# Optimization experiments

Measured on AMD Instinct MI355X. Metric: run time of the kernel, lower is better.

## Reference

```python
"""One layer of a hybrid decoder trunk with parallel head groups (Hymba-style), followed by the final RMSNorm.

Inputs:
  x   (BATCH, SEQ, D_MODEL) float32  residual stream
  mem (BATCH, MEM_LEN, D_MODEL) float32  fixed memory tokens
  plus learned parameters (see setup_inputs).
Output: (BATCH, SEQ, D_MODEL).

Per layer:
  1. x += W_out( concat[ norm(dilated-window attention heads), norm(short gated conv channels) ] ),
     with both head groups cut from ONE combined input projection of rmsnorm(x).
  2. x += 4-head cross-attention from rmsnorm(x) into rmsnorm(mem).
  3. x += squared-ReLU MLP(rmsnorm(x)).
Then a final RMSNorm.
"""
import math
import jax, jax.numpy as jnp
from jax import lax

D_MODEL = 1024
BATCH = 8
SEQ = 4096
DEPTH = 1

MEM_LEN = 256
ATT_WIDTH = D_MODEL // 2
HEAD_DIM = 64
N_ATT_HEADS = ATT_WIDTH // HEAD_DIM
CONV_WIDTH = D_MODEL - ATT_WIDTH
CONV_K = 3
DILATED_PATTERNS = ((128, 1), (512, 4), (2048, 16))
N_MEM_HEADS = 4
MEM_HEAD_DIM = D_MODEL // N_MEM_HEADS
D_FF = 4 * D_MODEL
NORM_EPS = 1e-6
NEG_INF = -1e30
IN_COLS = 3 * ATT_WIDTH + 3 * CONV_WIDTH


def rms_norm(x, g):
    xf = x.astype(jnp.float32)
    y = xf * lax.rsqrt(jnp.mean(xf * xf, axis=-1, keepdims=True) + NORM_EPS)
    return (y * g.astype(jnp.float32)).astype(x.dtype)


def dilated_window_attention(q, k, v, window, dilation):
    """Causal dilated sliding-window attention, NoPE.
    q, k, v: (B, S, H, E). Query t attends to keys t - j*dilation, j = 0..window//dilation.
    Keys are gathered by stride: positions are regrouped by residue mod dilation, giving
    subsequences on which the pattern is a plain causal band of window//dilation steps,
    evaluated as banded blocks (current block + previous block).
    Returns output (B, S, H, E) and log softmax denominator (B, S, H) in float32."""
    b, s, h, e = q.shape
    steps = window // dilation
    span = steps * dilation
    s_pad = -(-s // span) * span
    nb = s_pad // span
    pad = ((0, 0), (0, s_pad - s), (0, 0), (0, 0))

    def blocks(t):
        return jnp.pad(t, pad).reshape(b, nb, steps, dilation, h, e)

    def with_prev(t):
        prev = jnp.pad(t, ((0, 0), (1, 0), (0, 0), (0, 0), (0, 0), (0, 0)))[:, :-1]
        return jnp.concatenate([prev, t], axis=2)

    qb = blocks(q)
    kk = with_prev(blocks(k))
    vv = with_prev(blocks(v))
    scale = 1.0 / math.sqrt(e)
    scores = jnp.einsum('bnqrhe,bnkrhe->bnrhqk', qb, kk).astype(jnp.float32) * scale
    i = jnp.arange(steps)[:, None]
    j = jnp.arange(2 * steps)[None, :]
    band = (j >= i) & (j <= i + steps)
    has_prev = (jnp.arange(nb) > 0)[:, None, None]
    valid = band[None] & (has_prev | (j[None] >= steps))
    scores = jnp.where(valid[None, :, None, None], scores, NEG_INF)
    lse = jax.nn.logsumexp(scores, axis=-1)
    p = jnp.exp(scores - lse[..., None]).astype(v.dtype)
    o = jnp.einsum('bnrhqk,bnkrhe->bnqrhe', p, vv)
    o = o.reshape(b, s_pad, h, e)[:, :s]
    lse = jnp.transpose(lse, (0, 1, 4, 2, 3)).reshape(b, s_pad, h)[:, :s]
    return o, lse


def short_gated_conv(bg, cg, xc, conv_w):
    """y = B * causal_depthwise_conv3(C * x); inputs (B, S, CONV_WIDTH), conv_w (CONV_K, CONV_WIDTH)."""
    u = cg * xc
    up = jnp.pad(u, ((0, 0), (CONV_K - 1, 0), (0, 0)))
    s = u.shape[1]
    conv = sum(up[:, tap:tap + s] * conv_w[tap] for tap in range(CONV_K))
    return bg * conv


def hybrid_mixer(h, w_in, conv_w, g_attn_out, g_conv_out, w_out):
    b, s, _ = h.shape
    proj = h @ w_in
    q, k, v, bg, cg, xc = jnp.split(proj, 6, axis=-1)
    q = q.reshape(b, s, N_ATT_HEADS, HEAD_DIM)
    k = k.reshape(b, s, N_ATT_HEADS, HEAD_DIM)
    v = v.reshape(b, s, N_ATT_HEADS, HEAD_DIM)
    outs, lses = [], []
    for window, dilation in DILATED_PATTERNS:
        o, lse = dilated_window_attention(q, k, v, window, dilation)
        outs.append(o)
        lses.append(lse)
    mix_w = jax.nn.softmax(jnp.stack(lses, axis=0), axis=0)
    attn = jnp.einsum('pbsh,pbshe->bshe', mix_w, jnp.stack(outs, axis=0).astype(jnp.float32))
    attn = attn.astype(h.dtype).reshape(b, s, ATT_WIDTH)
    conv = short_gated_conv(bg, cg, xc, conv_w)
    merged = jnp.concatenate([rms_norm(attn, g_attn_out), rms_norm(conv, g_conv_out)], axis=-1)
    return merged @ w_out


def memory_cross_attention(h, mem_n, w_q_mem, w_kv_mem, w_o_mem):
    b, s, _ = h.shape
    q = (h @ w_q_mem).reshape(b, s, N_MEM_HEADS, MEM_HEAD_DIM)
    kv = mem_n @ w_kv_mem
    k, v = jnp.split(kv, 2, axis=-1)
    k = k.reshape(b, MEM_LEN, N_MEM_HEADS, MEM_HEAD_DIM)
    v = v.reshape(b, MEM_LEN, N_MEM_HEADS, MEM_HEAD_DIM)
    scores = jnp.einsum('bshe,bmhe->bhsm', q, k).astype(jnp.float32) / math.sqrt(MEM_HEAD_DIM)
    p = jax.nn.softmax(scores, axis=-1).astype(v.dtype)
    o = jnp.einsum('bhsm,bmhe->bshe', p, v).reshape(b, s, D_MODEL)
    return o @ w_o_mem


def squared_relu_mlp(h, w_up, w_down):
    a = jax.nn.relu(h @ w_up)
    return (a * a) @ w_down


def setup_inputs(seed: int = 0) -> dict:
    key = jax.random.key(seed)
    ks = jax.random.split(key, 17)
    f32 = jnp.float32

    def dense(k, fan_in, shape, gain=1.0):
        return jax.random.normal(k, shape, f32) * (gain * fan_in ** -0.5)

    def gain(k, n):
        return 1.0 + 0.02 * jax.random.normal(k, (n,), f32)

    return {
        "x": jax.random.normal(ks[0], (BATCH, SEQ, D_MODEL), f32),
        "mem": jax.random.normal(ks[1], (BATCH, MEM_LEN, D_MODEL), f32),
        "g_mix": gain(ks[2], D_MODEL),
        "w_in": dense(ks[3], D_MODEL, (D_MODEL, IN_COLS)),
        "conv_w": dense(ks[4], CONV_K, (CONV_K, CONV_WIDTH)),
        "g_attn_out": gain(ks[5], ATT_WIDTH),
        "g_conv_out": gain(ks[6], CONV_WIDTH),
        "w_out": dense(ks[7], D_MODEL, (D_MODEL, D_MODEL), 0.5),
        "g_xattn": gain(ks[8], D_MODEL),
        "g_mem": gain(ks[9], D_MODEL),
        "w_q_mem": dense(ks[10], D_MODEL, (D_MODEL, D_MODEL)),
        "w_kv_mem": dense(ks[11], D_MODEL, (D_MODEL, 2 * D_MODEL)),
        "w_o_mem": dense(ks[12], D_MODEL, (D_MODEL, D_MODEL), 0.5),
        "g_mlp": gain(ks[13], D_MODEL),
        "w_up": dense(ks[14], D_MODEL, (D_MODEL, D_FF)),
        "w_down": dense(ks[15], D_FF, (D_FF, D_MODEL), 0.5),
        "g_final": gain(ks[16], D_MODEL),
    }


def reference(x, mem, g_mix, w_in, conv_w, g_attn_out, g_conv_out, w_out,
              g_xattn, g_mem, w_q_mem, w_kv_mem, w_o_mem,
              g_mlp, w_up, w_down, g_final):
    for _ in range(DEPTH):
        x = x + hybrid_mixer(rms_norm(x, g_mix), w_in, conv_w, g_attn_out, g_conv_out, w_out)
        x = x + memory_cross_attention(rms_norm(x, g_xattn), rms_norm(mem, g_mem),
                                       w_q_mem, w_kv_mem, w_o_mem)
        x = x + squared_relu_mlp(rms_norm(x, g_mlp), w_up, w_down)
    return rms_norm(x, g_final)
```

## Files before the change

kernel.hip:

```cpp
#include <hip/hip_runtime.h>
#include <hip/hip_cooperative_groups.h>
#include <cstdio>
#include <cstdint>
namespace cg = cooperative_groups;

#ifndef N_LAUNCHES
#define N_LAUNCHES 1
#endif
#ifndef NAIVE_ATTN
#define NAIVE_ATTN 0
#endif

namespace pg8 {
#define PG8_LAS __attribute__((address_space(3)))
typedef unsigned short bf16_t;
typedef short bf16x8 __attribute__((ext_vector_type(8)));
typedef float f32x4 __attribute__((ext_vector_type(4)));
typedef unsigned u32x4 __attribute__((ext_vector_type(4)));
constexpr int BM = 256, BK = 64, HALF = 128, HTB = HALF * BK * 2  , STAGE_BYTES = 8 * HTB, NXCD = 8, WGM = 8;

__host__ __device__ __forceinline__ int lds_byte(int r, int c) { const int st = (r >> 4) * 2 + (c >> 5), rr = r & 15, cc = c & 31, ob = rr * 64 + cc * 2; return st * 1024 + (ob ^ (((ob >> 9) & 1) << 5)); }
__host__ __device__ __forceinline__ void stage_rc(int b, int& R, int& C) { const int st = b / 1024, sb = b % 1024, swz = sb ^ (((sb >> 9) & 1) << 5); R = (st >> 1) * 16 + swz / 64; C = (st & 1) * 32 + (swz % 64) / 2; }
__host__ __device__ __forceinline__ int perm32(int rho) { const int n = rho >> 4, i = rho & 15; return 8 * (i >> 2) + 4 * n + (i & 3); }

// ... 32 lines not shown
};
template <bool BASE_BF16> struct EpiResid {
    static constexpr bool PERM = true, AFTER_DRAIN = false;
    const void* base; float* out; bf16_t* xb; float* SS;
    __device__ __forceinline__ void operator()(f32x4 (&acc)[2][2][4][2], const Unit& u, int wr, int wc, int fr, int fq) const {
        const int row0 = u.pm * BM + wr * 64 + fr, col0 = u.pn * BM + wc * 32 + 8 * fq;
#pragma unroll
        for (int ai = 0; ai < 2; ++ai)
#pragma unroll
            for (int m = 0; m < 4; ++m) { const int row = row0 + ai * HALF + m * 16; float ss = 0.f;
#pragma unroll
                for (int bj = 0; bj < 2; ++bj) { const size_t off = (size_t)row * 1024 + col0 + bj * HALF;
                    f32x4 b0, b1;
                    if (BASE_BF16) { const u32x4 w = *(const u32x4*)((const bf16_t*)base + off);
                        b0 = (f32x4){__uint_as_float(w.x << 16), __uint_as_float(w.x & 0xffff0000u), __uint_as_float(w.y << 16), __uint_as_float(w.y & 0xffff0000u)};
                        b1 = (f32x4){__uint_as_float(w.z << 16), __uint_as_float(w.z & 0xffff0000u), __uint_as_float(w.w << 16), __uint_as_float(w.w & 0xffff0000u)}; }
                    else { b0 = *(const f32x4*)((const float*)base + off); b1 = *(const f32x4*)((const float*)base + off + 4); }
                    const f32x4 v0 = acc[ai][bj][m][0] + b0, v1 = acc[ai][bj][m][1] + b1;
                    if (out) { *(f32x4*)(out + off) = v0; *(f32x4*)(out + off + 4) = v1; }
                    if (xb) *(u32x4*)(xb + off) = pack8(v0, v1);
                    ss += ((v0[0] * v0[0] + v0[1] * v0[1]) + (v0[2] * v0[2] + v0[3] * v0[3])) + ((v1[0] * v1[0] + v1[1] * v1[1]) + (v1[2] * v1[2] + v1[3] * v1[3])); }
                if (SS) { ss += __shfl_xor(ss, 16); ss += __shfl_xor(ss, 32); if (fq == 0) SS[(size_t)row * 16 + u.pn * 4 + wc] = ss; }
                asm volatile("" ::: "memory"); }
    }
};
struct EpiRelu2 {
    static constexpr bool PERM = true, AFTER_DRAIN = false;
    const float* SS; bf16_t* O;
    __device__ __forceinline__ void operator()(f32x4 (&acc)[2][2][4][2], const Unit& u, int wr, int wc, int fr, int fq) const {
        const int row0 = u.pm * BM + wr * 64 + fr, col0 = u.pn * BM + wc * 32 + 8 * fq;
#pragma unroll
        for (int ai = 0; ai < 2; ++ai)
#pragma unroll
            for (int m = 0; m < 4; ++m) { const int row = row0 + ai * HALF + m * 16;
                const float rs = 1.0f / sqrtf(sum16(SS + (size_t)row * 16) * (1.0f / 1024.0f) + 1e-6f);
                bf16_t* rowp = O + (size_t)row * 4096 + col0;
#pragma unroll
                for (int bj = 0; bj < 2; ++bj) { f32x4 v0 = acc[ai][bj][m][0] * rs, v1 = acc[ai][bj][m][1] * rs;
#pragma unroll
                    for (int e = 0; e < 4; ++e) { const float a = fmaxf(v0[e], 0.f), b = fmaxf(v1[e], 0.f); v0[e] = a * a; v1[e] = b * b; }
                    *(u32x4*)(rowp + bj * HALF) = pack8(v0, v1); } }
    }
};
struct EpiSoftmax {
    static constexpr bool PERM = true, AFTER_DRAIN = false;
    const float* SS; bf16_t* P; PG8_LAS float* xch;
    __device__ __forceinline__ void operator()(f32x4 (&acc)[2][2][4][2], const Unit& u, int wr, int wc, int fr, int fq) const {
        const int row0 = u.pm * BM + wr * 64 + fr, col0 = u.pn * BM + wc * 32 + 8 * fq;
        float mw[2][4];
#pragma unroll
        for (int ai = 0; ai < 2; ++ai)
#pragma unroll
            for (int m = 0; m < 4; ++m) { const int row = row0 + ai * HALF + m * 16; const int rl = ai * HALF + wr * 64 + m * 16 + fr;
                const float sc = (1.0f / sqrtf(sum16(SS + (size_t)row * 16) * (1.0f / 1024.0f) + 1e-6f)) * (0.0625f * 1.4426950408889634f);
                float mx = -3.0e38f;
#pragma unroll
                for (int bj = 0; bj < 2; ++bj)
#pragma unroll
                    for (int n = 0; n < 2; ++n) { f32x4 v = acc[ai][bj][m][n] * sc; acc[ai][bj][m][n] = v; mx = fmaxf(mx, fmaxf(fmaxf(v[0], v[1]), fmaxf(v[2], v[3]))); }
                mx = fmaxf(mx, __shfl_xor(mx, 16)); mx = fmaxf(mx, __shfl_xor(mx, 32));
                float l = 0.f;
#pragma unroll
                for (int bj = 0; bj < 2; ++bj)
#pragma unroll
                    for (int n = 0; n < 2; ++n) { f32x4 v = acc[ai][bj][m][n];
#pragma unroll
                        for (int e = 0; e < 4; ++e) { v[e] = exp2f(v[e] - mx); l += v[e]; }
                        acc[ai][bj][m][n] = v; }
                l += __shfl_xor(l, 16); l += __shfl_xor(l, 32);
                mw[ai][m] = mx;
                if (fq == 0) { xch[rl * 8 + wc * 2] = mx; xch[rl * 8 + wc * 2 + 1] = l; } }
        asm volatile("s_waitcnt lgkmcnt(0)\n\ts_barrier" ::: "memory");
#pragma unroll
        for (int ai = 0; ai < 2; ++ai)
#pragma unroll
            for (int m = 0; m < 4; ++m) { const int row = row0 + ai * HALF + m * 16; const int rl = ai * HALF + wr * 64 + m * 16 + fr;
                const f32x4 x0 = *(const PG8_LAS f32x4*)(xch + rl * 8), x1 = *(const PG8_LAS f32x4*)(xch + rl * 8 + 4);
                const float M = fmaxf(fmaxf(x0[0], x0[2]), fmaxf(x1[0], x1[2]));
                const float L = (x0[1] * exp2f(x0[0] - M) + x0[3] * exp2f(x0[2] - M)) + (x1[1] * exp2f(x1[0] - M) + x1[3] * exp2f(x1[2] - M));
                const float fac = exp2f(mw[ai][m] - M) / L;
                bf16_t* rowp = P + (size_t)row * 1024 + col0;
#pragma unroll
                for (int bj = 0; bj < 2; ++bj) *(u32x4*)(rowp + bj * HALF) = pack8(acc[ai][bj][m][0] * fac, acc[ai][bj][m][1] * fac); }
        asm volatile("s_waitcnt lgkmcnt(0)" ::: "memory");
    }
};

template <class Epi, class Sched, bool ALIGN_EPI = false, bool SP2 = false>
__device__ __forceinline__ void gemm_phase(PG8_LAS unsigned char* lds, const Gemm g, const Sched& S, const Epi& E) {
    int tid = threadIdx.x; asm volatile("" : "+v"(tid));
    const int wid = __builtin_amdgcn_readfirstlane(tid >> 6), lane = tid & 63, wr = wid >> 2, wc = wid & 3, fr = lane & 15, fq = lane >> 4;
    const int K = g.K, nt = K / BK;
    unsigned voffA[2], voffB[2];
#pragma unroll
    for (int i = 0; i < 2; ++i) { int R, C; stage_rc(tid * 16 + i * 8192, R, C); const int Rb = Epi::PERM ? ((R & ~31) + perm32(R & 31)) : R;
        voffA[i] = (unsigned)(R * g.lda + C) * 2u; voffB[i] = (unsigned)(Rb * g.ldb + C) * 2u; }
    const size_t kstep = (size_t)(BK * 2);
    const size_t hstepA = (size_t)HALF * g.lda * 2, hstepB = (size_t)HALF * g.ldb * 2;
        const unsigned ldsw = (unsigned)wid * 1024u;
    const int aoff = lds_byte(wr * 64 + fr, fq * 8), boff = lds_byte(wc * 32 + fr, fq * 8);
#define PG8_SA(b, h) (((b) * 2 + (h)) * HTB)
#define PG8_SB(b, h) ((4 + (b) * 2 + (h)) * HTB)
#define PG8_STAGE(bufoff, gbase, voff) do { _Pragma("unroll") for (int _i = 0; _i < 2; ++_i) \
        __builtin_amdgcn_global_load_lds((const unsigned*)((const char*)(gbase) + (voff)[_i]), (PG8_LAS unsigned*)(lds + (bufoff) + ldsw + _i * 8192), 16, 0, 0); } while (0)
#define PG8_LDA(dst, b, h) do { _Pragma("unroll") for (int m = 0; m < 4; ++m) _Pragma("unroll") for (int k = 0; k < 2; ++k) dst[m][k] = *(const PG8_LAS bf16x8*)(lds + PG8_SA(b, h) + aoff + m * 2048 + k * 1024); } while (0)
#define PG8_LDB(dst, b, h) do { _Pragma("unroll") for (int n = 0; n < 2; ++n) _Pragma("unroll") for (int k = 0; k < 2; ++k) dst[n][k] = *(const PG8_LAS bf16x8*)(lds + PG8_SB(b, h) + boff + n * 2048 + k * 1024); } while (0)
#define PG8_MMA(ai, bj, At, Bt) do { __builtin_amdgcn_s_setprio(1); _Pragma("unroll") for (int m = 0; m < 4; ++m) _Pragma("unroll") for (int n = 0; n < 2; ++n) _Pragma("unroll") for (int k = 0; k < 2; ++k) \
        acc[ai][bj][m][n] = __builtin_amdgcn_mfma_f32_16x16x32_bf16(Bt[n][k], At[m][k], acc[ai][bj][m][n], 0, 0, 0); __builtin_amdgcn_s_setprio(0); } while (0)
#define PG8_WAIT_V(n) asm volatile("s_waitcnt vmcnt(" #n ")" ::: "memory")
#define PG8_WAIT_L(n) asm volatile("s_waitcnt lgkmcnt(" #n ")" ::: "memory")
#define PG8_BAR __builtin_amdgcn_s_barrier()
#define PG8_SCHED __builtin_amdgcn_sched_barrier(0)
    Unit cur, nxt; int ui = 0;
    if (!S.next(0, cur)) return;
    f32x4 acc[2][2][4][2];
#pragma unroll
    for (int a = 0; a < 2; ++a)
#pragma unroll
        for (int b = 0; b < 2; ++b)
#pragma unroll
            for (int m = 0; m < 4; ++m)
#pragma unroll
                for (int n = 0; n < 2; ++n) acc[a][b][m][n] = (f32x4){0.f, 0.f, 0.f, 0.f};
    bf16x8 At[4][2], B0[2][2], B1[2][2];
    const char* cA = cur.a; const char* cB = cur.b;
    S.a_ready(cur);
    if constexpr (SP2) {
        PG8_STAGE(PG8_SB(0, 0), cB, voffB); PG8_STAGE(PG8_SB(0, 1), cB + hstepB, voffB); PG8_STAGE(PG8_SA(0, 0), cA, voffA); PG8_STAGE(PG8_SA(0, 1), cA + hstepA, voffA);
        if (wr == 1) PG8_BAR;
        PG8_WAIT_V(2); PG8_BAR;
        PG8_STAGE(PG8_SB(1, 0), cB + kstep, voffB); PG8_STAGE(PG8_SA(1, 0), cA + kstep, voffA); PG8_STAGE(PG8_SB(1, 1), cB + hstepB + kstep, voffB);
        PG8_WAIT_V(6); PG8_BAR;
    } else {
        PG8_STAGE(PG8_SB(0, 0), cB, voffB); PG8_STAGE(PG8_SA(0, 0), cA, voffA); PG8_STAGE(PG8_SB(0, 1), cB + hstepB, voffB); PG8_STAGE(PG8_SA(0, 1), cA + hstepA, voffA);
        if (wr == 1) PG8_BAR;
        PG8_WAIT_V(4); PG8_BAR;
        PG8_STAGE(PG8_SB(1, 0), cB + kstep, voffB); PG8_STAGE(PG8_SA(1, 0), cA + kstep, voffA); PG8_STAGE(PG8_SB(1, 1), cB + hstepB + kstep, voffB);
        PG8_WAIT_V(6); PG8_BAR;
    }
    for (;;) {
        const bool has_next = S.next(ui + 1, nxt);
        const char* nA = has_next ? nxt.a : cA; const char* nB = has_next ? nxt.b : cB;
        for (int t = 0; t < nt; t += 2) {
            const bool last = (t == nt - 2);
            const char* a1 = cA + (size_t)(t + 1) * kstep;
            const char* a2 = last ? nA : cA + (size_t)(t + 2) * kstep; const char* b2 = last ? nB : cB + (size_t)(t + 2) * kstep;
            const char* a3 = a2 + kstep; const char* b3 = b2 + kstep;
            if (last && has_next) S.a_ready(nxt);
            if constexpr (SP2) {
            PG8_LDB(B0, 0, 0); PG8_LDB(B1, 0, 1); PG8_SCHED; PG8_LDA(At, 0, 0); PG8_STAGE(PG8_SA(1, 1), a1 + hstepA, voffA);
            PG8_WAIT_V(8); PG8_WAIT_L(0); PG8_BAR; PG8_MMA(0, 0, At, B0); PG8_MMA(0, 1, At, B1); PG8_BAR; PG8_SCHED;
            PG8_LDA(At, 0, 1); PG8_STAGE(PG8_SB(0, 0), b2, voffB); PG8_STAGE(PG8_SB(0, 1), b2 + hstepB, voffB); PG8_STAGE(PG8_SA(0, 0), a2, voffA);
            PG8_WAIT_V(8); PG8_WAIT_L(0); PG8_BAR; PG8_MMA(1, 0, At, B0); PG8_MMA(1, 1, At, B1); PG8_BAR; PG8_SCHED;
            PG8_LDB(B0, 1, 0); PG8_LDB(B1, 1, 1); PG8_SCHED; PG8_LDA(At, 1, 0); PG8_STAGE(PG8_SA(0, 1), a2 + hstepA, voffA);
            PG8_WAIT_V(8); PG8_WAIT_L(0); PG8_BAR; PG8_MMA(0, 0, At, B0); PG8_MMA(0, 1, At, B1); PG8_BAR; PG8_SCHED;
            PG8_LDA(At, 1, 1); PG8_STAGE(PG8_SB(1, 0), b3, voffB); PG8_STAGE(PG8_SB(1, 1), b3 + hstepB, voffB); PG8_STAGE(PG8_SA(1, 0), a3, voffA);
            PG8_WAIT_V(8); PG8_WAIT_L(0); PG8_BAR; PG8_MMA(1, 0, At, B0); PG8_MMA(1, 1, At, B1); PG8_BAR; PG8_SCHED;
            } else {
            PG8_LDB(B0, 0, 0); PG8_SCHED; PG8_LDA(At, 0, 0); PG8_STAGE(PG8_SA(1, 1), a1 + hstepA, voffA);
            PG8_WAIT_L(8); PG8_BAR; PG8_WAIT_L(0); PG8_MMA(0, 0, At, B0); PG8_BAR; PG8_SCHED;
            PG8_LDB(B1, 0, 1); PG8_STAGE(PG8_SB(0, 0), b2, voffB);
            PG8_BAR; PG8_WAIT_L(0); PG8_MMA(0, 1, At, B1); PG8_BAR;
            PG8_LDA(At, 0, 1); PG8_STAGE(PG8_SA(0, 0), a2, voffA);
            PG8_BAR; PG8_WAIT_L(0); PG8_MMA(1, 0, At, B0); PG8_BAR; PG8_SCHED;
            PG8_STAGE(PG8_SB(0, 1), b2 + hstepB, voffB);
            PG8_WAIT_V(6); PG8_BAR; PG8_MMA(1, 1, At, B1); PG8_BAR;
// ... 247 lines not shown
                for (int i = 0; i < 16; ++i) { const unsigned y = (unsigned)(x + (i & 3) + 8 * (i >> 2)); pt[i] = (y <= rng) ? pt[i] : -1.0e30f; mx = fmaxf(mx, pt[i]); }
                mx = swap32_max(mx);
                const float mn = fmaxf(m_run, mx), f = exp2f(m_run - mn); m_run = mn;
                float rsum = 0.f;
#pragma unroll
                for (int i = 0; i < 16; ++i) { pt[i] = exp2f(pt[i] - mn); rsum += pt[i]; }
                l = l * f + rsum;
#pragma unroll
                for (int i = 0; i < 16; ++i) { o0[i] *= f; o1[i] *= f; }
#pragma unroll
                for (int j = 0; j < 4; ++j) *(LAS u32x4*)(vbuf + vw_off + j * 512) = vc[j];
                const bf16x8 pf0 = packp(pt, 0), pf1 = packp(pt, 8);
#pragma unroll
                for (int ks = 0; ks < 2; ++ks) {
                    const s16x4 a0 = vtr(vbuf + vr_off + ks * 1024), a1 = vtr(vbuf + vr_off + ks * 1024 + 512);
                    const s16x4 b0 = vtr(vbuf + vr_off + 2048 + ks * 1024), b1 = vtr(vbuf + vr_off + 2048 + ks * 1024 + 512);
                    const bf16x8 v0 = {a0[0], a0[1], a0[2], a0[3], a1[0], a1[1], a1[2], a1[3]}, v1 = {b0[0], b0[1], b0[2], b0[3], b1[0], b1[1], b1[2], b1[3]};
                    o0 = __builtin_amdgcn_mfma_f32_32x32x16_bf16(v0, ks ? pf1 : pf0, o0, 0, 0, 0);
                    o1 = __builtin_amdgcn_mfma_f32_32x32x16_bf16(v1, ks ? pf1 : pf0, o1, 0, 0, 0);
                }
            }
#undef P2_LOAD
        }
        l = swap32_sum(l);
        const float inv = 1.0f / l;
        float ss = 0.f;
#pragma unroll
        for (int i = 0; i < 16; ++i) { o0[i] *= inv; o1[i] *= inv; ss += o0[i] * o0[i] + o1[i] * o1[i]; }
        ss = swap32_sum(ss);
        LAS float* sq = ssq + (it & 1) * 256;
        if (hi == 0) sq[h * 32 + r32] = ss;
        __syncthreads();
        float tot = 0.f;
#pragma unroll
        for (int hh = 0; hh < 8; ++hh) tot += sq[hh * 32 + r32];
        const float rs = 1.0f / sqrtf(tot * (1.0f / 512.0f) + EPS);
        const size_t token = (size_t)b * SEQ + base_t + 16 * r32;
        bf16* mrow = merged + token * 1024 + h * 64 + 4 * hi;
        const float* gp = g_a + h * 64 + 4 * hi;
#pragma unroll
        for (int g4 = 0; g4 < 4; ++g4) {
            const f32x4 ga = *(const f32x4*)(gp + 8 * g4), gb = *(const f32x4*)(gp + 32 + 8 * g4);
            u32x2 wa, wb;
            wa.x = pg8::cvt_pk_bf16(o0[4 * g4] * rs * ga[0], o0[4 * g4 + 1] * rs * ga[1]); wa.y = pg8::cvt_pk_bf16(o0[4 * g4 + 2] * rs * ga[2], o0[4 * g4 + 3] * rs * ga[3]);
            wb.x = pg8::cvt_pk_bf16(o1[4 * g4] * rs * gb[0], o1[4 * g4 + 1] * rs * gb[1]); wb.y = pg8::cvt_pk_bf16(o1[4 * g4 + 2] * rs * gb[2], o1[4 * g4 + 3] * rs * gb[3]);
            *(u32x2*)(mrow + 8 * g4) = wa; *(u32x2*)(mrow + 32 + 8 * g4) = wb;
        }
#pragma unroll 1
        for (int k = 0; k < 4; ++k) conv_part(proj, conv_w, g_c, merged, (int)((size_t)b * SEQ + base_t + 16 * (wave * 4 + k)), lane);
    }
}

constexpr int P2_UNITS = 3072, P2_KIMG = 0, P2_VIMG = 49152;
struct P2Unit { const bf16* pb; int h, p, dil, r, m0; size_t tokbase; };
__device__ __forceinline__ P2Unit p2_decode(int L, const bf16* proj) {
    P2Unit u; const int xcd = L & 7, idx = L >> 3, b = idx / 48, rem = idx % 48, uu = rem & 15; u.p = rem >> 4; u.h = xcd;
    const int dsh = 2 * u.p; u.dil = 1 << dsh; const int chunk = uu & ((16 >> dsh) - 1); u.r = uu >> (4 - dsh); u.m0 = chunk * 256;
    u.pb = proj + (size_t)b * SEQ * INC; u.tokbase = (size_t)b * SEQ; return u;
}
__device__ __forceinline__ void p2a_attn(const bf16* proj, bf16* op01, bf16* op2, float* lse, LAS unsigned char* lds, int G, int bx, int wave, int tid) {
    const int lane = tid & 63, r32 = lane & 31, hi = lane >> 5;
    const int vr_off = (4 * hi + ((lane & 15) >> 2)) * 64 + ((lane >> 4) & 1) * 32 + (lane & 3) * 8;
    u32x4 kreg[6], vreg[6]; bf16x8 qn[4];
#define P2A_ISSUE(LL) do { const P2Unit un = p2_decode((LL), proj); \
        { const bf16* qrow = un.pb + (size_t)((un.m0 + 32 * wave + r32) * un.dil + un.r) * INC + un.h * 64 + hi * 8; \
          _Pragma("unroll") for (int d0 = 0; d0 < 4; ++d0) qn[d0] = *(const bf16x8*)(qrow + d0 * 16); } \
        _Pragma("unroll") for (int j = 0; j < 6; ++j) { const int q = tid + 512 * j, row = q >> 3, ch = q & 7; const int pos = max(un.m0 - 128 + row, 0); \
          const bf16* kp = un.pb + (size_t)(pos * un.dil + un.r) * INC + 512 + un.h * 64 + ch * 8; kreg[j] = *(const u32x4*)kp; vreg[j] = *(const u32x4*)(kp + 512); } } while (0)
    int L = bx;
    if (L < P2_UNITS) P2A_ISSUE(L);
#pragma unroll 1
    for (; L < P2_UNITS; L += G) {
        const P2Unit u = p2_decode(L, proj);
        __syncthreads();
#pragma unroll
        for (int j = 0; j < 6; ++j) { const int q = tid + 512 * j, row = q >> 3, ch = q & 7;
            *(LAS u32x4*)(lds + P2_KIMG + row * 128 + ((ch ^ (row & 7)) * 16)) = kreg[j];
            *(LAS u32x4*)(lds + P2_VIMG + (row >> 5) * 4096 + (ch >> 2) * 2048 + (row & 31) * 64 + (ch & 3) * 16) = vreg[j]; }
        bf16x8 qf[4];
#pragma unroll
        for (int d0 = 0; d0 < 4; ++d0) qf[d0] = qn[d0];
        __syncthreads();
        if (L + G < P2_UNITS) P2A_ISSUE(L + G);
        f32x16 o0, o1;
#pragma unroll
        for (int i = 0; i < 16; ++i) { o0[i] = 0.f; o1[i] = 0.f; }
        float m_run = -1.0e20f, l = 0.f;
#pragma unroll
        for (int j = 0; j < 5; ++j) {
            const int kt = wave + j;
            if (u.m0 - 128 + 32 * kt >= 0) {
                const LAS unsigned char* kb = lds + P2_KIMG + kt * 4096 + r32 * 128;
                f32x16 pt;
#pragma unroll
                for (int i = 0; i < 16; ++i) pt[i] = 0.f;
#pragma unroll
                for (int d0 = 0; d0 < 4; ++d0) { const bf16x8 kf = *(const LAS bf16x8*)(kb + (((2 * d0 + hi) ^ (r32 & 7)) * 16)); pt = __builtin_amdgcn_mfma_f32_32x32x16_bf16(kf, qf[d0], pt, 0, 0, 0); }
                if (j == 0) {
#pragma unroll
                    for (int i = 0; i < 16; ++i) { const int kk = (i & 3) + 8 * (i >> 2) + 4 * hi; pt[i] = (kk >= r32) ? pt[i] : -1.0e30f; } }
                if (j == 4) {
#pragma unroll
                    for (int i = 0; i < 16; ++i) { const int kk = (i & 3) + 8 * (i >> 2) + 4 * hi; pt[i] = (kk <= r32) ? pt[i] : -1.0e30f; } }
                float mx = pt[0];
#pragma unroll
                for (int i = 1; i < 16; ++i) mx = fmaxf(mx, pt[i]);
                mx = swap32_max(mx);
                const float mn = fmaxf(m_run, mx), f = __builtin_amdgcn_exp2f(m_run - mn); m_run = mn;
                float rsum = 0.f;
#pragma unroll
                for (int i = 0; i < 16; ++i) { pt[i] = __builtin_amdgcn_exp2f(pt[i] - mn); rsum += pt[i]; }
                l = l * f + rsum;
#pragma unroll
                for (int i = 0; i < 16; ++i) { o0[i] *= f; o1[i] *= f; }
                const bf16x8 pf0 = packp(pt, 0), pf1 = packp(pt, 8);
                const LAS unsigned char* vb = lds + P2_VIMG + kt * 4096 + vr_off;
#pragma unroll
                for (int ks = 0; ks < 2; ++ks) {
                    const s16x4 a0 = vtr(vb + ks * 1024), a1 = vtr(vb + ks * 1024 + 512), b0 = vtr(vb + 2048 + ks * 1024), b1 = vtr(vb + 2048 + ks * 1024 + 512);
                    const bf16x8 v0 = {a0[0], a0[1], a0[2], a0[3], a1[0], a1[1], a1[2], a1[3]}, v1 = {b0[0], b0[1], b0[2], b0[3], b1[0], b1[1], b1[2], b1[3]};
                    o0 = __builtin_amdgcn_mfma_f32_32x32x16_bf16(v0, ks ? pf1 : pf0, o0, 0, 0, 0);
                    o1 = __builtin_amdgcn_mfma_f32_32x32x16_bf16(v1, ks ? pf1 : pf0, o1, 0, 0, 0);
                }
            }
        }
        l = swap32_sum(l);
        const float inv = 1.0f / l;
        const size_t token = u.tokbase + (size_t)(u.m0 + 32 * wave + r32) * u.dil + u.r;
        bf16* orow = (u.p == 2 ? op2 : op01 + (size_t)u.p * MTOK * AW) + token * AW + u.h * 64 + 4 * hi;
#pragma unroll
        for (int g4 = 0; g4 < 4; ++g4) {
            u32x2 wa, wb;
            wa.x = pg8::cvt_pk_bf16(o0[4 * g4] * inv, o0[4 * g4 + 1] * inv); wa.y = pg8::cvt_pk_bf16(o0[4 * g4 + 2] * inv, o0[4 * g4 + 3] * inv);
            wb.x = pg8::cvt_pk_bf16(o1[4 * g4] * inv, o1[4 * g4 + 1] * inv); wb.y = pg8::cvt_pk_bf16(o1[4 * g4 + 2] * inv, o1[4 * g4 + 3] * inv);
            *(u32x2*)(orow + 8 * g4) = wa; *(u32x2*)(orow + 32 + 8 * g4) = wb;
        }
        if (hi == 0) lse[((size_t)u.p * MTOK + token) * 8 + u.h] = m_run + __builtin_amdgcn_logf(l);
    }
#undef P2A_ISSUE
}
__device__ __forceinline__ void p3_merge(const bf16* proj, const bf16* op01, const bf16* op2, const float* lse, const float* conv_w, const float* g_a, const float* g_c, bf16* merged, int gw, int NGW, int lane) {
#pragma unroll 1
    for (int token = gw; token < MTOK; token += NGW) {
        const int hh = lane >> 3, c0 = 8 * lane;
        const float l0 = lse[(size_t)token * 8 + hh], l1 = lse[((size_t)MTOK + token) * 8 + hh], l2 = lse[((size_t)2 * MTOK + token) * 8 + hh];
        const float mx = fmaxf(l0, fmaxf(l1, l2));
        float w0 = __builtin_amdgcn_exp2f(l0 - mx), w1 = __builtin_amdgcn_exp2f(l1 - mx), w2 = __builtin_amdgcn_exp2f(l2 - mx);
        const float winv = 1.0f / (w0 + w1 + w2); w0 *= winv; w1 *= winv; w2 *= winv;
        float a0[8], a1[8], a2[8];
        unpack8(*(const u32x4*)(op01 + (size_t)token * AW + c0), a0); unpack8(*(const u32x4*)(op01 + ((size_t)MTOK + token) * AW + c0), a1); unpack8(*(const u32x4*)(op2 + (size_t)token * AW + c0), a2);
        float y[8]; float ss = 0.f;
#pragma unroll
        for (int e = 0; e < 8; ++e) { y[e] = w0 * a0[e] + w1 * a1[e] + w2 * a2[e]; ss += y[e] * y[e]; }
        const float rs = 1.0f / sqrtf(wave_sum(ss) * (1.0f / 512.0f) + EPS);
        u32x4 o;
#pragma unroll
        for (int i = 0; i < 4; ++i) o[i] = pk2(y[2 * i] * rs * g_a[c0 + 2 * i], y[2 * i + 1] * rs * g_a[c0 + 2 * i + 1]);
        *(u32x4*)(merged + (size_t)token * 1024 + c0) = o;
        conv_part(proj, conv_w, g_c, merged, token, lane);
    }
}
__device__ __forceinline__ void p8_final(float* out, const float* g, int gw, int NGW, int lane) {
    for (int m = gw; m < MTOK; m += NGW) {
        f32x4* xr = (f32x4*)(out + (size_t)m * 1024) + lane; const f32x4* gr = (const f32x4*)g + lane;
        f32x4 v[4]; float s = 0.f;
#pragma unroll
        for (int j = 0; j < 4; ++j) { v[j] = xr[64 * j]; s += (v[j][0] * v[j][0] + v[j][1] * v[j][1]) + (v[j][2] * v[j][2] + v[j][3] * v[j][3]); }
        const float rs = 1.0f / sqrtf(wave_sum(s) * (1.0f / 1024.0f) + EPS);
#pragma unroll
        for (int j = 0; j < 4; ++j) xr[64 * j] = v[j] * rs * gr[64 * j];
    }
}

#define RLX_AGENT __ATOMIC_RELAXED, __HIP_MEMORY_SCOPE_AGENT
#define XB_TMO      128
#define XB_XCNT(j)  (256  + 64 * (j))
#define XB_XSUB(j)  (1280 + 64 * (j))
#define XB_XGEN(j)  (2304 + 64 * (j))
#define XB_TOP      3328
#define XB_TOPGEN   3392
#define XCD_BAR_WORDS 3456
#define XB_SPIN_CAP (1u << 18)

__device__ __forceinline__ unsigned xb_ld(unsigned* p)              { return __hip_atomic_load(p, __ATOMIC_RELAXED, __HIP_MEMORY_SCOPE_AGENT); }
__device__ __forceinline__ unsigned xb_add(unsigned* p, unsigned v) { return __hip_atomic_fetch_add(p, v, __ATOMIC_RELAXED, __HIP_MEMORY_SCOPE_AGENT); }
__device__ __forceinline__ unsigned xb_xcc_id() { return (unsigned)__builtin_amdgcn_s_getreg((3 << 11) | 20) & 0xFu; }
#define XB_SPIN(cond, bar) do { unsigned _sp = 0; while (cond) { __builtin_amdgcn_s_sleep(1); \
    if ((++_sp & 255u) == 0u) { if (xb_ld(&(bar)[XB_TMO])) break; if (_sp > XB_SPIN_CAP) { atomicAdd(&(bar)[XB_TMO], 1u); break; } } } } while (0)

struct XcdBarrier {
    unsigned* bar; unsigned x;
    volatile LAS unsigned* st;
};

__device__ __forceinline__ XcdBarrier xcd_barrier_post(unsigned* bar, volatile LAS unsigned* st) {
    XcdBarrier b; b.bar = bar; b.x = xb_xcc_id(); b.st = st;
    if (threadIdx.x == 0) (void)xb_add(&bar[XB_XCNT(b.x)], 1u);
    return b;
}
__device__ __forceinline__ void xcd_barrier_complete(unsigned* bar, unsigned x, unsigned& nloc, unsigned& nx) {
    const unsigned G = gridDim.x * gridDim.y * gridDim.z;
    unsigned sum, cnt, mine, sp = 0u;
    for (;;) {
        sum = 0u; cnt = 0u; mine = 0u;
#pragma unroll
        for (unsigned j = 0; j < 16; ++j) { const unsigned c = xb_ld(&bar[XB_XCNT(j)]); sum += c; cnt += (c > 0u) ? 1u : 0u; mine = (j == x) ? c : mine; }
        if (sum == G) break;
        __builtin_amdgcn_s_sleep(1);
        if ((++sp & 255u) == 0u) { if (xb_ld(&bar[XB_TMO])) break; if (sp > XB_SPIN_CAP) { atomicAdd(&bar[XB_TMO], 1u); break; } }
    }
    nloc = mine > 0u ? mine : 1u; nx = cnt > 0u ? cnt : 1u;
}

__device__ __forceinline__ void xcd_barrier(const XcdBarrier& b) {
    asm volatile("s_waitcnt vmcnt(0)" ::: "memory");
    __syncthreads();
    if (threadIdx.x == 0) {
        unsigned* bar = b.bar;
        __builtin_amdgcn_s_waitcnt(0);
        unsigned nloc = b.st[0], nx = b.st[1];
        if (nloc == 0u) { xcd_barrier_complete(bar, b.x, nloc, nx); b.st[0] = nloc; b.st[1] = nx; }
        const unsigned old = xb_add(&bar[XB_XSUB(b.x)], 1u);
        const unsigned gen = old / nloc;
        if (old + 1u == (gen + 1u) * nloc) {
            __builtin_amdgcn_fence(__ATOMIC_RELEASE, "agent");
            asm volatile("s_waitcnt vmcnt(0)" ::: "memory");
            const unsigned og = xb_add(&bar[XB_TOP], 1u);
            const unsigned tg = og / nx;
            if (og + 1u == (tg + 1u) * nx) xb_add(&bar[XB_TOPGEN], 1u);
            else XB_SPIN(xb_ld(&bar[XB_TOPGEN]) == tg, bar);
            __builtin_amdgcn_fence(__ATOMIC_ACQUIRE, "agent");
            xb_add(&bar[XB_XGEN(b.x)], 1u);
            asm volatile("s_waitcnt vmcnt(0)" ::: "memory");
        } else {
            XB_SPIN(xb_ld(&bar[XB_XGEN(b.x)]) == gen, bar);
            __builtin_amdgcn_fence(__ATOMIC_ACQUIRE, "agent");
            asm volatile("s_waitcnt vmcnt(0)" ::: "memory");
        }
    }
    __syncthreads();
}
constexpr int NPHASE = 10;
#ifndef DUP_PHASE
#define DUP_PHASE -1
#endif
#define NREP(k) ((k) == DUP_PHASE ? 2 : 1)
__global__ void __launch_bounds__(NWAVES * 64, 2) mega(Args a) {
    extern __shared__ __attribute__((aligned(16))) unsigned char lds_raw[];
    LAS unsigned char* lds = (LAS unsigned char*)lds_raw;
    const int wave = __builtin_amdgcn_readfirstlane((int)threadIdx.x >> 6);
#define LANE() ({ int t_ = threadIdx.x; asm volatile("" : "+v"(t_)); t_ & 63; })
    const int G = gridDim.x, bx = blockIdx.x;
    const int gw = bx * NWAVES + wave, NGW = G * NWAVES;
    unsigned char* ws = a.ws;
    const int lo = a.ph_lo, hi = a.ph_hi;
    if (lo < 0) cg::this_grid().sync();
    volatile LAS unsigned* MISC = (volatile LAS unsigned*)(lds + XCH_OFF + 8192);
    if (threadIdx.x < 64) MISC[threadIdx.x] = 0u;
    __syncthreads();
    XcdBarrier bar; bar.bar = (unsigned*)ws; bar.x = 0; bar.st = nullptr;
    if (hi - lo > 1) bar = xcd_barrier_post((unsigned*)ws, MISC + 8);
#define IN(k) (lo <= (k) && (k) < hi)
#define SEAM(k) do { if (IN(k) && IN((k) + 1)) xcd_barrier(bar); } while (0)
    bf16* const H1 = (bf16*)(ws + WS_H1); bf16* const PROJ = (bf16*)(ws + WS_PROJ); bf16* const MRG = (bf16*)(ws + WS_MRG); bf16* const HID = (bf16*)(ws + WS_HID);
    bf16* const KV = (bf16*)(ws + WS_KV); bf16* const MT = (bf16*)(ws + WS_MT); bf16* const NT = (bf16*)(ws + WS_NT);
    float* const SS1 = (float*)(ws + WS_SS1); float* const SS2 = (float*)(ws + WS_SS2);

    enum { PH_PRO = 0, PH_PROJ, PH_ATTN, PH_MERGE, PH_WOUT, PH_S, PH_PN, PH_UP, PH_DOWN, PH_FINAL };
    bf16* const OP01 = (bf16*)(ws + WS_OP01); bf16* const OP2 = (bf16*)(ws + WS_OP2); float* const LSE = (float*)(ws + WS_LSE);
    if (IN(PH_PRO)) for (int rep = 0; rep < NREP(PH_PRO); ++rep) { p0_prologue(a, lds, gw, NGW, wave, LANE()); __syncthreads(); }
    SEAM(PH_PRO);
    if (IN(PH_PROJ)) for (int rep = 0; rep < NREP(PH_PROJ); ++rep) {
        { pg8::Gemm g{1024, 1024, 1024}; SchedStd S; S.init(H1, 1024, ws + WS_WIN, 1024, MTOK, INC, G, bx); pg8::EpiStore E{PROJ, INC, 2, 0.125f * LOG2E};
          pg8::gemm_phase<pg8::EpiStore, SchedStd, true, true>(lds, g, S, E); }
        { pg8::Gemm g{1024, 1024, 1024}; SchedStd S; S.init(ws + WS_MEMN, 1024, ws + WS_WKV, 1024, MMEM, 2048, G, bx); pg8::EpiStore E{KV, 2048, 0, 1.0f};
          pg8::gemm_phase<pg8::EpiStore, SchedStd, true, true>(lds, g, S, E); }
    }
    SEAM(PH_PROJ);
    if (IN(PH_ATTN)) for (int rep = 0; rep < NREP(PH_ATTN); ++rep) {
        int k256 = 256; asm volatile("" : "+s"(k256));
        { pg8::Gemm g{k256, 2048, 1024}; SchedMt S{G, bx, (const char*)KV, (const char*)(ws + WS_WQS)}; pg8::EpiStore E{MT, 1024, 0, 1.0f};
          pg8::gemm_phase<pg8::EpiStore, SchedMt, true, true>(lds, g, S, E); }
        { pg8::Gemm g{k256, 1024, 2048}; SchedNt S{G, bx, (const char*)KV, (const char*)(ws + WS_WO)}; pg8::EpiStore E{NT, 1024, 0, 1.0f};
          pg8::gemm_phase<pg8::EpiStore, SchedNt, true, true>(lds, g, S, E); }
#if NAIVE_ATTN
        p2_naive(PROJ, a.in[I_CONVW], a.in[I_GATT], a.in[I_GCONV], MRG, gw, NGW, LANE());
#else
        { int t_ = threadIdx.x; asm volatile("" : "+v"(t_)); p2a_attn(PROJ, OP01, OP2, LSE, lds, G, bx, wave, t_); }
#endif
    }
    SEAM(PH_ATTN);
#if !NAIVE_ATTN
    if (IN(PH_MERGE)) for (int rep = 0; rep < NREP(PH_MERGE); ++rep) p3_merge(PROJ, OP01, OP2, LSE, a.in[I_CONVW], a.in[I_GATT], a.in[I_GCONV], MRG, gw, NGW, LANE());
#endif
    SEAM(PH_MERGE);
    if (IN(PH_WOUT)) for (int rep = 0; rep < NREP(PH_WOUT); ++rep) { pg8::Gemm g{1024, 1024, 1024}; SchedStd S; S.init(MRG, 1024, ws + WS_WOUT, 1024, MTOK, 1024, G, bx); pg8::EpiResid<false> E{a.in[I_X], nullptr, H1, SS1};
        pg8::gemm_phase<pg8::EpiResid<false>, SchedStd, true, true>(lds, g, S, E); }
    SEAM(PH_WOUT);
    if (IN(PH_S)) for (int rep = 0; rep < NREP(PH_S); ++rep) { pg8::Gemm g{1024, 1024, 1024}; SchedStd S; S.init(H1, 1024, MT, 1024, MTOK, 1024, G, bx, 4, (size_t)1024 * 1024 * 2); pg8::EpiSoftmax E{SS1, PROJ, (LAS float*)(lds + XCH_OFF)};
        pg8::gemm_phase<pg8::EpiSoftmax, SchedStd, true, true>(lds, g, S, E); }
    SEAM(PH_S);
    if (IN(PH_PN)) { pg8::Gemm g{1024, 1024, 1024}; SchedStd S; S.init(PROJ, 1024, NT, 1024, MTOK, 1024, G, bx, 4, (size_t)1024 * 1024 * 2); pg8::EpiResid<true> E{H1, nullptr, MRG, SS2};
        pg8::gemm_phase<pg8::EpiResid<true>, SchedStd, true, true>(lds, g, S, E); }
    SEAM(PH_PN);
    if (IN(PH_UP)) for (int rep = 0; rep < NREP(PH_UP); ++rep) { pg8::Gemm g{1024, 1024, 1024}; SchedStd S; S.init(MRG, 1024, ws + WS_WUP, 1024, MTOK, FF, G, bx); pg8::EpiRelu2 E{SS2, HID};
        pg8::gemm_phase<pg8::EpiRelu2, SchedStd, true, true>(lds, g, S, E); }
    SEAM(PH_UP);
    if (IN(PH_DOWN)) { pg8::Gemm g{4096, 4096, 4096}; SchedStd S; S.init(HID, 4096, ws + WS_WDN, 4096, MTOK, 1024, G, bx); pg8::EpiResid<true> E{MRG, a.out, nullptr, nullptr};
        pg8::gemm_phase<pg8::EpiResid<true>, SchedStd, true, true>(lds, g, S, E); }
    SEAM(PH_DOWN);
    if (IN(PH_FINAL)) p8_final(a.out, a.in[I_GFIN], gw, NGW, LANE());
#undef IN
#undef SEAM
}

extern "C" void kernel_launch(void* const* d_in, const int* in_sizes, int n_in, void* d_out, int out_size, void* d_ws, size_t ws_size, hipStream_t stream) {
    static int grid = 0;
    if (grid == 0) {
        if (n_in != 17 || in_sizes[0] != MTOK * DM || out_size != MTOK * DM || ws_size < WS_END) { fprintf(stderr, "kernel_launch: unexpected shapes (n_in %d, in0 %d, out %d, ws %zu); nothing launched\n", n_in, n_in > 0 ? in_sizes[0] : -1, out_size, ws_size); grid = -1; return; }
        int dev = 0, cus = 0, per_cu = 0;
        if (hipGetDevice(&dev) != hipSuccess || hipDeviceGetAttribute(&cus, hipDeviceAttributeMultiprocessorCount, dev) != hipSuccess) { grid = -1; return; }
        if (hipFuncSetAttribute((const void*)mega, hipFuncAttributeMaxDynamicSharedMemorySize, LDS_BYTES) != hipSuccess) { fprintf(stderr, "kernel_launch: hipFuncSetAttribute failed\n"); grid = -1; return; }
        if (hipOccupancyMaxActiveBlocksPerMultiprocessor(&per_cu, (const void*)mega, NWAVES * 64, LDS_BYTES) != hipSuccess || per_cu < 1) { fprintf(stderr, "kernel_launch: occupancy query says %d\n", per_cu); per_cu = 1; }
        (void)hipGetLastError();
        grid = cus * per_cu;
    }
    if (grid < 0) return;
    Args a{};
    for (int i = 0; i < 17; ++i) a.in[i] = (const float*)d_in[i];
    a.out = (float*)d_out; a.ws = (unsigned char*)d_ws;
#if N_LAUNCHES == 1
    if (hipMemsetAsync(d_ws, 0, 16384, stream) != hipSuccess) { fprintf(stderr, "kernel_launch: hipMemsetAsync failed\n"); return; }
    a.ph_lo = 0; a.ph_hi = NPHASE;
    void* args[] = {&a};
    hipError_t e = hipLaunchCooperativeKernel((const void*)mega, dim3(grid), dim3(NWAVES * 64), args, LDS_BYTES, stream);
    if (e != hipSuccess) fprintf(stderr, "kernel_launch: cooperative launch failed: %s (grid %d)\n", hipGetErrorString(e), grid);
#else
    for (int li = 0; li < NPHASE; ++li) { a.ph_lo = li; a.ph_hi = li + 1; hipLaunchKernelGGL(mega, dim3(grid), dim3(NWAVES * 64), LDS_BYTES, stream, a); }
#endif
}
```

Before: 1.259 ms.

## Fuse final RMSNorm into down-proj epilogue; restructure window attention softmax to single-pass

The down-projection GEMM epilogue now adds the residual, computes per-row partial sums of squares, publishes them to global slots, and waits on a per-row-panel counter. It then applies the final RMSNorm and gain directly, which removes a grid-wide barrier and a separate final pass over the output. This cross-tile spin-wait only runs when the grid is 256 blocks, and it relies on every tile of a row panel being co-resident, with a bounded spin as a fallback. Separately, the dilated-window attention computes all five score tiles first, takes one global max, and does a single exp pass, replacing the online-softmax rescaling. That trades higher register pressure for fewer rescale multiplies.

```diff
diff --git a/kernel.hip b/kernel.hip
--- a/kernel.hip
+++ b/kernel.hip
@@ -138,6 +138,57 @@
                 bf16_t* rowp = P + (size_t)row * 1024 + col0;
 #pragma unroll
                 for (int bj = 0; bj < 2; ++bj) *(u32x4*)(rowp + bj * HALF) = pack8(acc[ai][bj][m][0] * fac, acc[ai][bj][m][1] * fac); }
+        asm volatile("s_waitcnt lgkmcnt(0)" ::: "memory");
+    }
+};
+
+struct EpiFinal {
+    static constexpr bool PERM = true, AFTER_DRAIN = false;
+    const bf16_t* base; float* out; const float* gain; unsigned* slots; unsigned* cnt; PG8_LAS float* tab;
+    __device__ __forceinline__ void operator()(f32x4 (&acc)[2][2][4][2], const Unit& u, int wr, int wc, int fr, int fq) const {
+        const int row0 = u.pm * BM + wr * 64 + fr, col0 = u.pn * BM + wc * 32 + 8 * fq;
+        const int lane = fr + 16 * fq, wid = wr * 4 + wc;
+        PG8_LAS float* Ptab = tab; PG8_LAS float* Stab = tab + 1024;
+#pragma unroll
+        for (int ai = 0; ai < 2; ++ai)
+#pragma unroll
+            for (int m = 0; m < 4; ++m) { const int row = row0 + ai * HALF + m * 16; float ss = 0.f;
+#pragma unroll
+                for (int bj = 0; bj < 2; ++bj) { const size_t off = (size_t)row * 1024 + col0 + bj * HALF;
+                    const u32x4 w = *(const u32x4*)(base + off);
+                    const f32x4 b0 = (f32x4){__uint_as_float(w.x << 16), __uint_as_float(w.x & 0xffff0000u), __uint_as_float(w.y << 16), __uint_as_float(w.y & 0xffff0000u)};
+                    const f32x4 b1 = (f32x4){__uint_as_float(w.z << 16), __uint_as_float(w.z & 0xffff0000u), __uint_as_float(w.w << 16), __uint_as_float(w.w & 0xffff0000u)};
+                    const f32x4 v0 = acc[ai][bj][m][0] + b0, v1 = acc[ai][bj][m][1] + b1; acc[ai][bj][m][0] = v0; acc[ai][bj][m][1] = v1;
+                    ss += ((v0[0] * v0[0] + v0[1] * v0[1]) + (v0[2] * v0[2] + v0[3] * v0[3])) + ((v1[0] * v1[0] + v1[1] * v1[1]) + (v1[2] * v1[2] + v1[3] * v1[3])); }
+                ss += __shfl_xor(ss, 16); ss += __shfl_xor(ss, 32);
+                if (fq == 0) Ptab[(ai * HALF + wr * 64 + m * 16 + fr) * 4 + wc] = ss; }
+        asm volatile("s_waitcnt lgkmcnt(0)\n\ts_barrier" ::: "memory");
+        const int rowl = wid * 32 + (lane & 31);
+        if (lane < 32) { const f32x4 p = *(const PG8_LAS f32x4*)(Ptab + rowl * 4);
+            __hip_atomic_store(slots + ((size_t)(u.pm * BM + rowl) * 4 + u.pn), __float_as_uint((p[0] + p[1]) + (p[2] + p[3])), __ATOMIC_RELAXED, __HIP_MEMORY_SCOPE_AGENT); }
+        asm volatile("s_waitcnt vmcnt(0)" ::: "memory");
+        if (lane == 0) __hip_atomic_fetch_add(cnt + 64 * u.pm, 1u, __ATOMIC_RELAXED, __HIP_MEMORY_SCOPE_AGENT);
+        if (wid == 0) {
+            unsigned sp = 0;
+            while ((unsigned)__builtin_amdgcn_readfirstlane(__hip_atomic_load(cnt + 64 * u.pm, __ATOMIC_RELAXED, __HIP_MEMORY_SCOPE_AGENT)) < 32u) { __builtin_amdgcn_s_sleep(2); if (++sp > (1u << 22)) break; }
+            __builtin_amdgcn_fence(__ATOMIC_ACQUIRE, "agent");
+        }
+        asm volatile("s_waitcnt vmcnt(0) lgkmcnt(0)\n\ts_barrier" ::: "memory");
+        if (lane < 32) { const unsigned* sl = slots + (size_t)(u.pm * BM + rowl) * 4; float t = 0.f;
+#pragma unroll
+            for (int k = 0; k < 4; ++k) t += __uint_as_float(__hip_atomic_load(sl + k, __ATOMIC_RELAXED, __HIP_MEMORY_SCOPE_AGENT));
+            Stab[rowl] = 1.0f / sqrtf(t * (1.0f / 1024.0f) + 1e-6f); }
+        asm volatile("s_waitcnt vmcnt(0) lgkmcnt(0)\n\ts_barrier" ::: "memory");
+        f32x4 g[2][2];
+#pragma unroll
+        for (int bj = 0; bj < 2; ++bj) { g[bj][0] = *(const f32x4*)(gain + col0 + bj * HALF); g[bj][1] = *(const f32x4*)(gain + col0 + bj * HALF + 4); }
+#pragma unroll
+        for (int ai = 0; ai < 2; ++ai)
+#pragma unroll
+            for (int m = 0; m < 4; ++m) { const int row = row0 + ai * HALF + m * 16; const float rs = Stab[ai * HALF + wr * 64 + m * 16 + fr];
+#pragma unroll
+                for (int bj = 0; bj < 2; ++bj) { const size_t off = (size_t)row * 1024 + col0 + bj * HALF;
+                    *(f32x4*)(out + off) = acc[ai][bj][m][0] * rs * g[bj][0]; *(f32x4*)(out + off + 4) = acc[ai][bj][m][1] * rs * g[bj][1]; } }
         asm volatile("s_waitcnt lgkmcnt(0)" ::: "memory");
     }
 };
@@ -551,38 +602,43 @@
         for (int d0 = 0; d0 < 4; ++d0) qf[d0] = qn[d0];
         __syncthreads();
         if (L + G < P2_UNITS) P2A_ISSUE(L + G);
-        f32x16 o0, o1;
-#pragma unroll
-        for (int i = 0; i < 16; ++i) { o0[i] = 0.f; o1[i] = 0.f; }
-        float m_run = -1.0e20f, l = 0.f;
+        f32x16 pt[5];
 #pragma unroll
         for (int j = 0; j < 5; ++j) {
             const int kt = wave + j;
             if (u.m0 - 128 + 32 * kt >= 0) {
                 const LAS unsigned char* kb = lds + P2_KIMG + kt * 4096 + r32 * 128;
-                f32x16 pt;
-#pragma unroll
-                for (int i = 0; i < 16; ++i) pt[i] = 0.f;
-#pragma unroll
-                for (int d0 = 0; d0 < 4; ++d0) { const bf16x8 kf = *(const LAS bf16x8*)(kb + (((2 * d0 + hi) ^ (r32 & 7)) * 16)); pt = __builtin_amdgcn_mfma_f32_32x32x16_bf16(kf, qf[d0], pt, 0, 0, 0); }
-                if (j == 0) {
-#pragma unroll
-                    for (int i = 0; i < 16; ++i) { const int kk = (i & 3) + 8 * (i >> 2) + 4 * hi; pt[i] = (kk >= r32) ? pt[i] : -1.0e30f; } }
-                if (j == 4) {
-#pragma unroll
-                    for (int i = 0; i < 16; ++i) { const int kk = (i & 3) + 8 * (i >> 2) + 4 * hi; pt[i] = (kk <= r32) ? pt[i] : -1.0e30f; } }
-                float mx = pt[0];
-#pragma unroll
-                for (int i = 1; i < 16; ++i) mx = fmaxf(mx, pt[i]);
-                mx = swap32_max(mx);
-                const float mn = fmaxf(m_run, mx), f = __builtin_amdgcn_exp2f(m_run - mn); m_run = mn;
-                float rsum = 0.f;
-#pragma unroll
-                for (int i = 0; i < 16; ++i) { pt[i] = __builtin_amdgcn_exp2f(pt[i] - mn); rsum += pt[i]; }
-                l = l * f + rsum;
-#pragma unroll
-                for (int i = 0; i < 16; ++i) { o0[i] *= f; o1[i] *= f; }
-                const bf16x8 pf0 = packp(pt, 0), pf1 = packp(pt, 8);
+#pragma unroll
+                for (int i = 0; i < 16; ++i) pt[j][i] = 0.f;
+#pragma unroll
+                for (int d0 = 0; d0 < 4; ++d0) { const bf16x8 kf = *(const LAS bf16x8*)(kb + (((2 * d0 + hi) ^ (r32 & 7)) * 16)); pt[j] = __builtin_amdgcn_mfma_f32_32x32x16_bf16(kf, qf[d0], pt[j], 0, 0, 0); }
+            } else {
+#pragma unroll
+                for (int i = 0; i < 16; ++i) pt[j][i] = -1.0e30f;
+            }
+        }
+#pragma unroll
+        for (int i = 0; i < 16; ++i) { const int kk = (i & 3) + 8 * (i >> 2) + 4 * hi;
+            pt[0][i] = (kk >= r32) ? pt[0][i] : -1.0e30f;
+            pt[4][i] = (kk <= r32) ? pt[4][i] : -1.0e30f; }
+        float mxa = fmaxf(pt[0][0], pt[1][0]), mxb = fmaxf(pt[2][0], pt[3][0]), mxc = pt[4][0];
+#pragma unroll
+        for (int i = 1; i < 16; ++i) { mxa = fmaxf(mxa, fmaxf(pt[0][i], pt[1][i])); mxb = fmaxf(mxb, fmaxf(pt[2][i], pt[3][i])); mxc = fmaxf(mxc, pt[4][i]); }
+        const float m_run = swap32_max(fmaxf(fmaxf(mxa, mxb), mxc));
+        float la = 0.f, lb = 0.f;
+#pragma unroll
+        for (int j = 0; j < 5; ++j)
+#pragma unroll
+            for (int i = 0; i < 16; i += 2) { pt[j][i] = __builtin_amdgcn_exp2f(pt[j][i] - m_run); pt[j][i + 1] = __builtin_amdgcn_exp2f(pt[j][i + 1] - m_run); la += pt[j][i]; lb += pt[j][i + 1]; }
+        float l = la + lb;
+        f32x16 o0, o1;
+#pragma unroll
+        for (int i = 0; i < 16; ++i) { o0[i] = 0.f; o1[i] = 0.f; }
+#pragma unroll
+        for (int j = 0; j < 5; ++j) {
+            const int kt = wave + j;
+            if (u.m0 - 128 + 32 * kt >= 0) {
+                const bf16x8 pf0 = packp(pt[j], 0), pf1 = packp(pt[j], 8);
                 const LAS unsigned char* vb = lds + P2_VIMG + kt * 4096 + vr_off;
 #pragma unroll
                 for (int ks = 0; ks < 2; ++ks) {
@@ -710,6 +766,7 @@
     __syncthreads();
 }
 constexpr int NPHASE = 10;
+constexpr int CW_PANEL = 4096;
 #ifndef DUP_PHASE
 #define DUP_PHASE -1
 #endif
@@ -775,10 +832,16 @@
     if (IN(PH_UP)) for (int rep = 0; rep < NREP(PH_UP); ++rep) { pg8::Gemm g{1024, 1024, 1024}; SchedStd S; S.init(MRG, 1024, ws + WS_WUP, 1024, MTOK, FF, G, bx); pg8::EpiRelu2 E{SS2, HID};
         pg8::gemm_phase<pg8::EpiRelu2, SchedStd, true, true>(lds, g, S, E); }
     SEAM(PH_UP);
-    if (IN(PH_DOWN)) { pg8::Gemm g{4096, 4096, 4096}; SchedStd S; S.init(HID, 4096, ws + WS_WDN, 4096, MTOK, 1024, G, bx); pg8::EpiResid<true> E{MRG, a.out, nullptr, nullptr};
-        pg8::gemm_phase<pg8::EpiResid<true>, SchedStd, true, true>(lds, g, S, E); }
-    SEAM(PH_DOWN);
-    if (IN(PH_FINAL)) p8_final(a.out, a.in[I_GFIN], gw, NGW, LANE());
+    const bool fuse_final = (G == 256) && IN(PH_DOWN) && IN(PH_FINAL);
+    if (IN(PH_DOWN)) { pg8::Gemm g{4096, 4096, 4096}; SchedStd S; S.init(HID, 4096, ws + WS_WDN, 4096, MTOK, 1024, G, bx);
+        if (fuse_final) { pg8::EpiFinal E{MRG, a.out, a.in[I_GFIN], (unsigned*)(ws + WS_SS1), (unsigned*)ws + CW_PANEL, (LAS float*)(lds + XCH_OFF)};
+            pg8::gemm_phase<pg8::EpiFinal, SchedStd, true, true>(lds, g, S, E); }
+        else { pg8::EpiResid<true> E{MRG, a.out, nullptr, nullptr};
+            pg8::gemm_phase<pg8::EpiResid<true>, SchedStd, true, true>(lds, g, S, E); } }
+    if (!fuse_final) {
+        SEAM(PH_DOWN);
+        if (IN(PH_FINAL)) p8_final(a.out, a.in[I_GFIN], gw, NGW, LANE());
+    }
 #undef IN
 #undef SEAM
 }
@@ -799,7 +862,7 @@
     for (int i = 0; i < 17; ++i) a.in[i] = (const float*)d_in[i];
     a.out = (float*)d_out; a.ws = (unsigned char*)d_ws;
 #if N_LAUNCHES == 1
-    if (hipMemsetAsync(d_ws, 0, 16384, stream) != hipSuccess) { fprintf(stderr, "kernel_launch: hipMemsetAsync failed\n"); return; }
+    if (hipMemsetAsync(d_ws, 0, 65536, stream) != hipSuccess) { fprintf(stderr, "kernel_launch: hipMemsetAsync failed\n"); return; }
     a.ph_lo = 0; a.ph_hi = NPHASE;
     void* args[] = {&a};
     hipError_t e = hipLaunchCooperativeKernel((const void*)mega, dim3(grid), dim3(NWAVES * 64), args, LDS_BYTES, stream);
```

After: 1.207 ms. -4.1%, faster.
